# Kernel tuning notes

Measured on AMD Instinct MI355X. Metric: run time of the kernel, lower is better.

The kernel has to match this reference:

```python
"""Hybrid autoregressive decoder trunk: DEPTH post-norm (DeepNorm) layers.

Layer i uses token mixer (i mod 2) alone:
  even layers: short gated convolution mixer  y = W_out(B * conv3(C * h)),  [B|C|h] = x W_in
  odd layers : gated DeltaNet linear attention (one combined q/k/v/z/beta/a projection,
               causal width-4 depthwise conv + SiLU on q/k/v, L2-normalised q/k,
               per-head data-dependent decay, chunked delta rule, gated RMSNorm, W_out)
Every layer is followed by a dense SwiGLU channel mixer. Each sub-layer is applied as
  x <- LayerNorm(alpha * x + f(x)),  alpha = (2*DEPTH)^(1/4).

Input : x (BATCH, SEQ, D_MODEL) float32 plus per-layer parameters (stacked per mixer type).
Output: (BATCH, SEQ, D_MODEL).
"""
import jax
import jax.numpy as jnp
from jax import lax
import numpy as np

D_MODEL = 2048
BATCH = 2
SEQ = 8192
DEPTH = 4

N_MIXERS = 2
SC_KERNEL = 3
DN_HEAD_DIM = 128
DN_KEY_HEADS = D_MODEL // DN_HEAD_DIM
DN_VALUE_HEADS = 2 * DN_KEY_HEADS
DN_KEY_DIM = DN_KEY_HEADS * DN_HEAD_DIM
DN_VALUE_DIM = DN_VALUE_HEADS * DN_HEAD_DIM
DN_QKV_DIM = 2 * DN_KEY_DIM + DN_VALUE_DIM
DN_PROJ_DIM = DN_QKV_DIM + DN_VALUE_DIM + 2 * DN_VALUE_HEADS
DN_CONV_KERNEL = 4
DN_CHUNK = 64
FFN_HIDDEN = -(-8 * D_MODEL // (3 * 256)) * 256
DEEPNORM_ALPHA = (2 * DEPTH) ** 0.25
DEEPNORM_BETA = (8 * DEPTH) ** -0.25
LN_EPS = 1e-5
RMS_EPS = 1e-6
N_SC_LAYERS = (DEPTH + 1) // 2
N_DN_LAYERS = DEPTH // 2


def layer_norm(x, gain, bias):
    xf = x.astype(jnp.float32)
    mu = jnp.mean(xf, -1, keepdims=True)
    var = jnp.mean(jnp.square(xf - mu), -1, keepdims=True)
    return ((xf - mu) * lax.rsqrt(var + LN_EPS) * gain + bias).astype(x.dtype)


def l2_normalize(t):
    return t * lax.rsqrt(jnp.sum(t * t, -1, keepdims=True) + RMS_EPS)


def causal_depthwise_conv(u, w):
    k = w.shape[0]
    s = u.shape[1]
    u_pad = jnp.pad(u, ((0, 0), (k - 1, 0), (0, 0)))
    out = u_pad[:, 0:s] * w[0]
    for j in range(1, k):
        out = out + u_pad[:, j:j + s] * w[j]
    return out


def short_conv_mixer(x, w_in, conv_w, w_out):
    proj = x @ w_in
    gate_b = proj[..., :D_MODEL]
    gate_c = proj[..., D_MODEL:2 * D_MODEL]
    h = proj[..., 2 * D_MODEL:]
    y = causal_depthwise_conv(gate_c * h, conv_w)
    return (gate_b * y) @ w_out


def chunk_gated_delta_rule(q, k, v, beta, g):
    b, s, h, dk = q.shape
    dv = v.shape[-1]
    c = DN_CHUNK
    n = s // c

    def blocks(t):
        return t.reshape(b, n, c, h, -1).transpose(0, 3, 1, 2, 4)

    q, k, v = blocks(q), blocks(k), blocks(v)
    beta = blocks(beta[..., None])[..., 0]
    g = lax.cumsum(blocks(g[..., None])[..., 0], axis=3)
    causal = jnp.tril(jnp.ones((c, c), dtype=bool))
    strict = jnp.tril(jnp.ones((c, c), dtype=bool), -1)
    decay = jnp.exp(jnp.where(causal, g[..., :, None] - g[..., None, :], -jnp.inf))
    k_beta = k * beta[..., None]
    v_beta = v * beta[..., None]
    a_kk = jnp.where(strict, jnp.einsum('bhncd,bhnmd->bhncm', k_beta, k) * decay, 0.0) + jnp.eye(c, dtype=q.dtype)
    rhs = jnp.concatenate([v_beta, k_beta * jnp.exp(g)[..., None]], axis=-1)
    sol = lax.linalg.triangular_solve(a_kk, rhs, left_side=True, lower=True)
    u = sol[..., :dv]
    w = sol[..., dv:]
    a_qk = jnp.einsum('bhncd,bhnmd->bhncm', q, k) * decay
    q_dec = q * jnp.exp(g)[..., None]
    k_tail = k * jnp.exp(g[..., -1:] - g)[..., None]
    chunk_decay = jnp.exp(g[..., -1])

    def step(state, inp):
        qd, kt, uc, wc, aqk, cd = inp
        v_new = uc - jnp.einsum('bhck,bhkv->bhcv', wc, state)
        o = jnp.einsum('bhck,bhkv->bhcv', qd, state) + jnp.einsum('bhcm,bhmv->bhcv', aqk, v_new)
        state = state * cd[..., None, None] + jnp.einsum('bhck,bhcv->bhkv', kt, v_new)
        return state, o

    xs = (jnp.moveaxis(q_dec, 2, 0), jnp.moveaxis(k_tail, 2, 0), jnp.moveaxis(u, 2, 0),
          jnp.moveaxis(w, 2, 0), jnp.moveaxis(a_qk, 2, 0), jnp.moveaxis(chunk_decay, 2, 0))
    _, o = lax.scan(step, jnp.zeros((b, h, dk, dv), q.dtype), xs)
    return o.transpose(1, 0, 3, 2, 4).reshape(b, s, h, dv)


def gated_deltanet(x, w_in, conv_w, a_log, dt_bias, norm_w, w_out):
    b, s, _ = x.shape
    proj = x @ w_in
    o1 = DN_QKV_DIM
    o2 = o1 + DN_VALUE_DIM
    o3 = o2 + DN_VALUE_HEADS
    qkv = proj[..., :o1]
    z = proj[..., o1:o2]
    beta_raw = proj[..., o2:o3]
    a_raw = proj[..., o3:]
    qkv = jax.nn.silu(causal_depthwise_conv(qkv, conv_w)).astype(jnp.float32)
    q = qkv[..., :DN_KEY_DIM].reshape(b, s, DN_KEY_HEADS, DN_HEAD_DIM)
    k = qkv[..., DN_KEY_DIM:2 * DN_KEY_DIM].reshape(b, s, DN_KEY_HEADS, DN_HEAD_DIM)
    v = qkv[..., 2 * DN_KEY_DIM:].reshape(b, s, DN_VALUE_HEADS, DN_HEAD_DIM)
    rep = DN_VALUE_HEADS // DN_KEY_HEADS
    q = jnp.repeat(l2_normalize(q) * (DN_HEAD_DIM ** -0.5), rep, axis=2)
    k = jnp.repeat(l2_normalize(k), rep, axis=2)
    beta = jax.nn.sigmoid(beta_raw.astype(jnp.float32))
    g = -jnp.exp(a_log.astype(jnp.float32)) * jax.nn.softplus(
        a_raw.astype(jnp.float32) + dt_bias.astype(jnp.float32))
    o = chunk_gated_delta_rule(q, k, v, beta, g)
    o = o * lax.rsqrt(jnp.mean(jnp.square(o), -1, keepdims=True) + RMS_EPS) * norm_w.astype(jnp.float32)
    o = o * jax.nn.silu(z.astype(jnp.float32).reshape(b, s, DN_VALUE_HEADS, DN_HEAD_DIM))
    return o.reshape(b, s, DN_VALUE_DIM).astype(x.dtype) @ w_out


def swiglu(x, w_gate_up, w_down):
    gu = x @ w_gate_up
    return (jax.nn.silu(gu[..., :FFN_HIDDEN]) * gu[..., FFN_HIDDEN:]) @ w_down


def setup_inputs(seed: int = 0) -> dict:
    key = jax.random.key(seed)
    ks = jax.random.split(key, 16)

    def normal(k, shape, scale):
        return jax.random.normal(k, shape, jnp.float32) * scale

    dt = jnp.exp(jax.random.uniform(ks[7], (N_DN_LAYERS, DN_VALUE_HEADS), jnp.float32,
                                    np.log(1e-3), np.log(1e-1)))
    return {
        'x': normal(ks[0], (BATCH, SEQ, D_MODEL), 1.0),
        'sc_w_in': normal(ks[1], (N_SC_LAYERS, D_MODEL, 3 * D_MODEL), D_MODEL ** -0.5),
        'sc_conv_w': normal(ks[2], (N_SC_LAYERS, SC_KERNEL, D_MODEL), SC_KERNEL ** -0.5),
        'sc_w_out': normal(ks[3], (N_SC_LAYERS, D_MODEL, D_MODEL), DEEPNORM_BETA * D_MODEL ** -0.5),
        'dn_w_in': normal(ks[4], (N_DN_LAYERS, D_MODEL, DN_PROJ_DIM), D_MODEL ** -0.5),
        'dn_conv_w': normal(ks[5], (N_DN_LAYERS, DN_CONV_KERNEL, DN_QKV_DIM), DN_CONV_KERNEL ** -0.5),
        'dn_a_log': jnp.log(jax.random.uniform(ks[6], (N_DN_LAYERS, DN_VALUE_HEADS), jnp.float32, 1.0, 16.0)),
        'dn_dt_bias': dt + jnp.log(-jnp.expm1(-dt)),
        'dn_norm_w': 1.0 + normal(ks[8], (N_DN_LAYERS, DN_HEAD_DIM), 0.01),
        'dn_w_out': normal(ks[9], (N_DN_LAYERS, DN_VALUE_DIM, D_MODEL), DEEPNORM_BETA * DN_VALUE_DIM ** -0.5),
        'ffn_w_gate_up': normal(ks[10], (DEPTH, D_MODEL, 2 * FFN_HIDDEN), D_MODEL ** -0.5),
        'ffn_w_down': normal(ks[11], (DEPTH, FFN_HIDDEN, D_MODEL), DEEPNORM_BETA * FFN_HIDDEN ** -0.5),
        'ln_gain': 1.0 + normal(ks[12], (DEPTH, 2, D_MODEL), 0.02),
        'ln_bias': normal(ks[13], (DEPTH, 2, D_MODEL), 0.02),
    }


def reference(x, sc_w_in, sc_conv_w, sc_w_out, dn_w_in, dn_conv_w, dn_a_log, dn_dt_bias,
              dn_norm_w, dn_w_out, ffn_w_gate_up, ffn_w_down, ln_gain, ln_bias):
    for i in range(DEPTH):
        j = i // N_MIXERS
        if i % N_MIXERS == 0:
            h = short_conv_mixer(x, sc_w_in[j], sc_conv_w[j], sc_w_out[j])
        else:
            h = gated_deltanet(x, dn_w_in[j], dn_conv_w[j], dn_a_log[j], dn_dt_bias[j],
                               dn_norm_w[j], dn_w_out[j])
        x = layer_norm(DEEPNORM_ALPHA * x + h, ln_gain[i, 0], ln_bias[i, 0])
        x = layer_norm(DEEPNORM_ALPHA * x + swiglu(x, ffn_w_gate_up[i], ffn_w_down[i]),
                       ln_gain[i, 1], ln_bias[i, 1])
    return x
```

## Files before the change

### kernel.hip

```cpp
#include <hip/hip_runtime.h>
#include <cstdio>
#include <cstdint>
namespace pg8 {
#define PG8_LAS __attribute__((address_space(3)))
typedef unsigned short bf16_t;
typedef short bf16x8 __attribute__((ext_vector_type(8)));
typedef float f32x4 __attribute__((ext_vector_type(4)));
typedef unsigned u32x4 __attribute__((ext_vector_type(4)));
constexpr int BM = 256, BK = 64, HALF = 128, HTB = HALF * BK * 2  , STAGE_BYTES = 8 * HTB, NXCD = 8, WGM = 8;

__host__ __device__ __forceinline__ int lds_byte(int r, int c) { const int st = (r >> 4) * 2 + (c >> 5), rr = r & 15, cc = c & 31, ob = rr * 64 + cc * 2; return st * 1024 + (ob ^ (((ob >> 9) & 1) << 5)); }
__host__ __device__ __forceinline__ void stage_rc(int b, int& R, int& C) { const int st = b / 1024, sb = b % 1024, swz = sb ^ (((sb >> 9) & 1) << 5); R = (st >> 1) * 16 + swz / 64; C = (st & 1) * 32 + (swz % 64) / 2; }
__host__ __device__ __forceinline__ int perm32(int rho) { const int n = rho >> 4, i = rho & 15; return 8 * (i >> 2) + 4 * n + (i & 3); }

struct Unit { int pm, pn; };
struct Gemm { const bf16_t* A; const bf16_t* Bt; int M, N, K; };

struct StaticOrder {
    int nM, nN, nwg, G, c;
    __host__ __device__ void init(int M, int N, int G_, int c_) { nM = M / BM; nN = N / BM; nwg = nM * nN; G = G_; c = c_; }
    __host__ __device__ bool next(int i, Unit& u) const {
        const long L = (long)i * G + c; if (L >= nwg) return false;
        int wgid = (int)L; { const int q = nwg / NXCD, r = nwg % NXCD, xcd = wgid % NXCD, off = wgid / NXCD; wgid = (xcd < r ? xcd * (q + 1) : r * (q + 1) + (xcd - r) * q) + off; }
        const int nig = WGM * nN, gid = wgid / nig, fm = gid * WGM, gsz = (nM - fm) < WGM ? (nM - fm) : WGM;
// ... 285 lines not shown
    }
    nloc = mine > 0u ? mine : 1u; nx = cnt > 0u ? cnt : 1u;
}

__device__ __forceinline__ void xcd_barrier(const XcdBarrier& b) {
    asm volatile("s_waitcnt vmcnt(0)" ::: "memory");
    __syncthreads();
    if (threadIdx.x == 0) {
        unsigned* bar = b.bar;
        __builtin_amdgcn_s_waitcnt(0);
        unsigned nloc = b.st[0], nx = b.st[1];
        if (nloc == 0u) { xcd_barrier_complete(bar, b.x, nloc, nx); b.st[0] = nloc; b.st[1] = nx; }
        const unsigned old = xb_add(&bar[XB_XSUB(b.x)], 1u);
        const unsigned gen = old / nloc;
        if (old + 1u == (gen + 1u) * nloc) {
            __builtin_amdgcn_fence(__ATOMIC_RELEASE, "agent");
            asm volatile("s_waitcnt vmcnt(0)" ::: "memory");
            const unsigned og = xb_add(&bar[XB_TOP], 1u);
            const unsigned tg = og / nx;
            if (og + 1u == (tg + 1u) * nx) xb_add(&bar[XB_TOPGEN], 1u);
            else XB_SPIN(xb_ld(&bar[XB_TOPGEN]) == tg, bar);
            __builtin_amdgcn_fence(__ATOMIC_ACQUIRE, "agent");
            xb_add(&bar[XB_XGEN(b.x)], 1u);
            asm volatile("s_waitcnt vmcnt(0)" ::: "memory");
        } else {
            XB_SPIN(xb_ld(&bar[XB_XGEN(b.x)]) == gen, bar);
            __builtin_amdgcn_fence(__ATOMIC_ACQUIRE, "agent");
            asm volatile("s_waitcnt vmcnt(0)" ::: "memory");
        }
    }
    __syncthreads();
}

__device__ __forceinline__ float wave_sum(float v) {
#pragma unroll
    for (int o = 1; o < 64; o <<= 1) v += __shfl_xor(v, o);
    return v;
}
__device__ __forceinline__ float sum16(float v) {
    v += __shfl_xor(v, 1); v += __shfl_xor(v, 2); v += __shfl_xor(v, 4); v += __shfl_xor(v, 8);
    return v;
}
template <int CTRL> __device__ __forceinline__ float dppf(float v) { return __builtin_bit_cast(float, __builtin_amdgcn_update_dpp(0, __builtin_bit_cast(int, v), CTRL, 0xF, 0xF, false)); }
__device__ __forceinline__ float rowsum16(float v) {
    v += dppf<0x128>(v); v += dppf<0x124>(v); v += dppf<0x122>(v); v += dppf<0x121>(v);
    return v;
}
__device__ __forceinline__ void unpack8(const v4u w, float (&f)[8]) {
    f[0] = bf_lo(w.x); f[1] = bf_hi(w.x); f[2] = bf_lo(w.y); f[3] = bf_hi(w.y); f[4] = bf_lo(w.z); f[5] = bf_hi(w.z); f[6] = bf_lo(w.w); f[7] = bf_hi(w.w);
}
__device__ __forceinline__ v4u pack8(const float (&f)[8]) { v4u o; o.x = pk2(f[0], f[1]); o.y = pk2(f[2], f[3]); o.z = pk2(f[4], f[5]); o.w = pk2(f[6], f[7]); return o; }

__device__ __forceinline__ void p0_transpose_item(const float* W, int ldw, int src_col0, bf16* WT, int K, int dst_row0, int k0, LAS float* scr, int lane) {
#pragma unroll 8
    for (int i = 0; i < 32; ++i) { const int kk = 2 * i + (lane >> 5); scr[kk * 33 + (lane & 31)] = W[(size_t)(k0 + kk) * ldw + src_col0 + (lane & 31)]; }
    LDS_WAIT(); asm volatile("" ::: "memory");
    const int c = lane & 7;
#pragma unroll
    for (int j = 0; j < 4; ++j) { const int n = (lane >> 3) + 8 * j; const LAS float* s = scr + (8 * c) * 33 + n;
        v4u o; o.x = pk2(s[0 * 33], s[1 * 33]); o.y = pk2(s[2 * 33], s[3 * 33]); o.z = pk2(s[4 * 33], s[5 * 33]); o.w = pk2(s[6 * 33], s[7 * 33]);
        *(GAS v4u*)(WT + (size_t)(dst_row0 + n) * K + k0 + 8 * c) = o; }
    LDS_WAIT(); asm volatile("" ::: "memory");
}

struct Ptrs {
    const float *x, *sc_w_in, *sc_conv_w, *sc_w_out, *dn_w_in, *dn_conv_w, *dn_a_log, *dn_dt_bias, *dn_norm_w, *dn_w_out, *ffn_gu, *ffn_down, *ln_gain, *ln_bias;
    float* out; unsigned char* ws;
};

__device__ __forceinline__ void p0_prologue(const Ptrs& P, LAS unsigned char* lds, int gw, int NGW, int wave, int lane) {
    LAS float* scr = (LAS float*)(lds + RING_OFF + wave * 16384);
    constexpr int I_SCIN = 32 * 192, I_SCOUT = 32 * 64, I_DNIN = 32 * 384, I_BA = 32 * 2, I_DNOUT = 64 * 64, I_GU = 32 * 352, I_DOWN = 88 * 64;
    constexpr int NITEMS = 2 * (I_SCIN + I_SCOUT + I_DNIN + I_BA + I_DNOUT) + 4 * (I_GU + I_DOWN);
    for (int it = gw; it < NITEMS; it += NGW) {
        int r = it; const float* W; int ldw, K, nblk, mode; bf16* WT; int layer;
        if (r < 2 * I_SCIN) { layer = r / I_SCIN; r -= layer * I_SCIN; W = P.sc_w_in + (size_t)layer * DM * 3 * DM; ldw = 3 * DM; K = DM; nblk = 192; mode = 1; WT = (bf16*)(P.ws + WS_W_SCIN) + (size_t)layer * 3 * DM * DM; }
        else { r -= 2 * I_SCIN;
        if (r < 2 * I_SCOUT) { layer = r / I_SCOUT; r -= layer * I_SCOUT; W = P.sc_w_out + (size_t)layer * DM * DM; ldw = DM; K = DM; nblk = 64; mode = 0; WT = (bf16*)(P.ws + WS_W_SCOUT) + (size_t)layer * DM * DM; }
        else { r -= 2 * I_SCOUT;
        if (r < 2 * I_DNIN) { layer = r / I_DNIN; r -= layer * I_DNIN; W = P.dn_w_in + (size_t)layer * DM * DNP; ldw = DNP; K = DM; nblk = 384; mode = 0; WT = (bf16*)(P.ws + WS_W_DNIN) + (size_t)layer * DNP_MAIN * DM; }
        else { r -= 2 * I_DNIN;
        if (r < 2 * I_BA) { layer = r / I_BA; r -= layer * I_BA; W = P.dn_w_in + (size_t)layer * DM * DNP; ldw = DNP; K = DM; nblk = 2; mode = 3; WT = (bf16*)(P.ws + WS_W_BA) + (size_t)layer * 64 * DM; }
        else { r -= 2 * I_BA;
        if (r < 2 * I_DNOUT) { layer = r / I_DNOUT; r -= layer * I_DNOUT; W = P.dn_w_out + (size_t)layer * VDIM * DM; ldw = DM; K = VDIM; nblk = 64; mode = 0; WT = (bf16*)(P.ws + WS_W_DNOUT) + (size_t)layer * DM * VDIM; }
        else { r -= 2 * I_DNOUT;
        if (r < 4 * I_GU) { layer = r / I_GU; r -= layer * I_GU; W = P.ffn_gu + (size_t)layer * DM * 2 * FF; ldw = 2 * FF; K = DM; nblk = 352; mode = 2; WT = (bf16*)(P.ws + WS_W_GU) + (size_t)layer * 2 * FF * DM; }
        else { r -= 4 * I_GU; layer = r / I_DOWN; r -= layer * I_DOWN; W = P.ffn_down + (size_t)layer * FF * DM; ldw = DM; K = FF; nblk = 64; mode = 0; WT = (bf16*)(P.ws + WS_W_DOWN) + (size_t)layer * DM * FF; } } } } } }
        const int kb = r / nblk, nb = r % nblk, n0 = 32 * nb;
        int src;
        if (mode == 0) src = n0;
        else if (mode == 1) { if (n0 < DM) src = n0; else { const int n2 = n0 - DM; src = DM + ((n2 >> 7) & 1) * DM + (n2 >> 8) * 128 + (n2 & 127); } }
        else if (mode == 2) src = ((n0 >> 7) & 1) * FF + (n0 >> 8) * 128 + (n0 & 127);
        else src = DNP_MAIN + n0;
        p0_transpose_item(W, ldw, src, WT, K, n0, 64 * kb, scr, lane);
    }
    bf16* XB = (bf16*)(P.ws + WS_XB);
    for (int m = gw; m < M; m += NGW) {
        const GAS f32x4* xr = (const GAS f32x4*)(P.x + (size_t)m * DM) + lane;
        GAS v2u* o8 = (GAS v2u*)(XB + (size_t)m * DM) + lane;
#pragma unroll
        for (int j = 0; j < 8; ++j) { const f32x4 v = xr[64 * j]; v2u o; o.x = pk2(v.x, v.y); o.y = pk2(v.z, v.w); o8[64 * j] = o; }
    }
}

__device__ __forceinline__ void ln_phase(const float* xin, const bf16* H, const float* gain, const float* bias, float* xout, bf16* XB, int gw, int NGW, int lane) {
    f32x4 g[8], bb[8];
#pragma unroll
    for (int j = 0; j < 8; ++j) { g[j] = ((const GAS f32x4*)gain)[lane + 64 * j]; bb[j] = ((const GAS f32x4*)bias)[lane + 64 * j]; }
// ... 12 lines not shown
        GAS f32x4* xo = (GAS f32x4*)(xout + (size_t)m * DM) + lane;
        GAS v2u* bo = (GAS v2u*)(XB + (size_t)m * DM) + lane;
#pragma unroll
        for (int j = 0; j < 8; ++j) { const f32x4 o = v[j] * rstd * g[j] + bb[j]; xo[64 * j] = o; v2u w; w.x = pk2(o.x, o.y); w.y = pk2(o.z, o.w); bo[64 * j] = w; }
    }
}

__device__ __forceinline__ void sc_conv_phase(const bf16* GB, const bf16* CU, const float* cw  , bf16* A2, int gt, int NGT) {
    constexpr int RB = 16, NCG = DM / 8, NITEMS = (M / RB) * NCG;
    for (int it = gt; it < NITEMS; it += NGT) {
        const int cgp = it % NCG, rb = it / NCG, c0 = cgp * 8, r0 = rb * RB;
        float w0[8], w1[8], w2[8];
#pragma unroll
        for (int e = 0; e < 8; e += 4) { const f32x4 a = *(const GAS f32x4*)(cw + c0 + e), b = *(const GAS f32x4*)(cw + DM + c0 + e), c = *(const GAS f32x4*)(cw + 2 * DM + c0 + e);
            w0[e] = a.x; w0[e + 1] = a.y; w0[e + 2] = a.z; w0[e + 3] = a.w; w1[e] = b.x; w1[e + 1] = b.y; w1[e + 2] = b.z; w1[e + 3] = b.w; w2[e] = c.x; w2[e + 1] = c.y; w2[e + 2] = c.z; w2[e + 3] = c.w; }
        float um2[8], um1[8];
        const bool first = (r0 % SEQ) == 0;
        if (first) {
#pragma unroll
            for (int e = 0; e < 8; ++e) { um2[e] = 0.f; um1[e] = 0.f; } }
        else { unpack8(*(const GAS v4u*)(CU + (size_t)(r0 - 2) * DM + c0), um2); unpack8(*(const GAS v4u*)(CU + (size_t)(r0 - 1) * DM + c0), um1); }
#pragma unroll 4
        for (int r = 0; r < RB; ++r) {
            float u0[8], gb[8], o[8];
            unpack8(*(const GAS v4u*)(CU + (size_t)(r0 + r) * DM + c0), u0);
            unpack8(*(const GAS v4u*)(GB + (size_t)(r0 + r) * DM + c0), gb);
#pragma unroll
            for (int e = 0; e < 8; ++e) { o[e] = gb[e] * (w0[e] * um2[e] + w1[e] * um1[e] + w2[e] * u0[e]); um2[e] = um1[e]; um1[e] = u0[e]; }
            *(GAS v4u*)(A2 + (size_t)(r0 + r) * DM + c0) = pack8(o);
        }
    }
}

__device__ __forceinline__ void dn_pre_phase(const bf16* QKVr, const float* cw  , bf16* QC, bf16* KC, bf16* VC, const float* BA, const float* a_log, const float* dt_bias, float* BETA, float* DEC, float* GL,
                                             int gw, int NGW, int lane, int gt, int NGT) {
    constexpr int RB = 8, NCG = QKV / 512, NITEMS = (M / RB) * NCG;
    for (int it = gw; it < NITEMS; it += NGW) {
        const int cgp = it % NCG, rb = it / NCG, c0 = cgp * 512 + lane * 8, r0 = rb * RB;
        float w[4][8];
#pragma unroll
        for (int j = 0; j < 4; ++j)
#pragma unroll
            for (int e = 0; e < 8; e += 4) { const f32x4 a = *(const GAS f32x4*)(cw + (size_t)j * QKV + c0 + e); w[j][e] = a.x; w[j][e + 1] = a.y; w[j][e + 2] = a.z; w[j][e + 3] = a.w; }
        float h3[8], h2[8], h1[8];
        const bool first = (r0 % SEQ) == 0;
        if (first) {
#pragma unroll
            for (int e = 0; e < 8; ++e) { h3[e] = 0.f; h2[e] = 0.f; h1[e] = 0.f; } }
        else { unpack8(*(const GAS v4u*)(QKVr + (size_t)(r0 - 3) * QKV + c0), h3); unpack8(*(const GAS v4u*)(QKVr + (size_t)(r0 - 2) * QKV + c0), h2); unpack8(*(const GAS v4u*)(QKVr + (size_t)(r0 - 1) * QKV + c0), h1); }
        bf16* dst; int ldd, cd; float qs = 1.f; bool norm;
        if (c0 < KDIM) { dst = QC; ldd = KDIM; cd = c0; norm = true; qs = 0.08838834764831845f; }
        else if (c0 < 2 * KDIM) { dst = KC; ldd = KDIM; cd = c0 - KDIM; norm = true; }
        else { dst = VC; ldd = VDIM; cd = c0 - 2 * KDIM; norm = false; }
#pragma unroll 2
        for (int r = 0; r < RB; ++r) {
            float u0[8], o[8]; float ss = 0.f;
            unpack8(*(const GAS v4u*)(QKVr + (size_t)(r0 + r) * QKV + c0), u0);
#pragma unroll
            for (int e = 0; e < 8; ++e) { const float c = w[0][e] * h3[e] + w[1][e] * h2[e] + w[2][e] * h1[e] + w[3][e] * u0[e]; o[e] = silu_f(c); ss += o[e] * o[e]; h3[e] = h2[e]; h2[e] = h1[e]; h1[e] = u0[e]; }
            if (norm) { ss = sum16(ss); const float sc = qs / sqrtf(ss + RMS_EPS);
#pragma unroll
                for (int e = 0; e < 8; ++e) o[e] *= sc; }
            *(GAS v4u*)(dst + (size_t)(r0 + r) * ldd + cd) = pack8(o);
        }
    }
    for (int i = gt; i < M * HV; i += NGT) {
        const int hv = i & (HV - 1), row = i >> 5;
        const float br = BA[(size_t)row * 64 + hv], ar = BA[(size_t)row * 64 + HV + hv];
        const float xx = ar + dt_bias[hv];
        const float sp = fmaxf(xx, 0.f) + log1pf(__expf(-fabsf(xx)));
        const float gg = -__expf(a_log[hv]) * sp;
        BETA[i] = 1.f / (1.f + __expf(-br));
        DEC[i] = __expf(gg);
        GL[i] = gg;
    }
}

__device__ __forceinline__ void ba_phase(const bf16* XB, const bf16* Wba, float* BA, LAS unsigned char* lds, int unit, int wave, int lane) {
    const int mt = wave & 1, nt = (wave >> 1) & 1, kh = wave >> 2, r = lane & 31, h = lane >> 5;
    const bf16* ap = XB + (size_t)(unit * 64 + mt * 32 + r) * DM + kh * 1024 + 8 * h;
    const bf16* bp = Wba + (size_t)(nt * 32 + r) * DM + kh * 1024 + 8 * h;
    f32x16 acc = {};
#pragma unroll 8
    for (int ks = 0; ks < 64; ++ks) {
        const bf16x8 a = *(const GAS bf16x8*)(ap + ks * 16), b = *(const GAS bf16x8*)(bp + ks * 16);
        acc = __builtin_amdgcn_mfma_f32_32x32x16_bf16(a, b, acc, 0, 0, 0);
    }
    LAS float* red = (LAS float*)(lds + RING_OFF);
    if (kh == 1) {
#pragma unroll
        for (int i = 0; i < 16; ++i) red[((wave - 4) * 16 + i) * 64 + lane] = acc[i]; }
    __syncthreads();
    if (kh == 0) {
#pragma unroll
        for (int i = 0; i < 16; ++i) { const float v = acc[i] + red[(wave * 16 + i) * 64 + lane];
            const int row = unit * 64 + mt * 32 + (i & 3) + 8 * (i >> 2) + 4 * h;
            BA[(size_t)row * 64 + nt * 32 + r] = v; } }
    __syncthreads();
}

__device__ __forceinline__ void dn_naive_phase(const bf16* QC, const bf16* KC, const bf16* VC, const float* BETA, const float* DEC, float* O, LAS unsigned char* lds, int unit, int tid) {
    constexpr int CT = 32, NCH = SEQ / CT;
    constexpr int BUF = 16384 + 16384 + 4096 + 256;
    const int bh = unit >> 2, vq = unit & 3, b = bh >> 5, hv = bh & 31, hk = hv >> 1;
    const int vl = tid >> 4, p = tid & 15;
    LAS float* ob = (LAS float*)(lds + 2 * BUF);
    const size_t row0 = (size_t)b * SEQ;
    const int lr = tid >> 4, lp = tid & 15;
    const bf16* qsrc = QC + (row0 + lr) * KDIM + hk * HD + lp * 8;
    const bf16* ksrc = KC + (row0 + lr) * KDIM + hk * HD + lp * 8;
// ... 61 lines not shown
        *(LAS v4u*)(lds + PL_K + rm_addr(row, p * 8)) = kv;
        const unsigned kw[4] = {kv.x, kv.y, kv.z, kv.w};
#pragma unroll
        for (int e2 = 0; e2 < 8; ++e2) *(LAS unsigned short*)(lds + PL_KT + kt_addr(p * 8 + e2, row)) = (unsigned short)((kw[e2 >> 1] >> ((e2 & 1) * 16)) & 0xffffu); }
#pragma unroll
    for (int e = 0; e < 4; ++e) { const int id = tid + 512 * e, row = id >> 5, p = id & 31;
        const v4u vv = *(const GAS v4u*)(VC + (tok0 + row) * VDIM + hk * 2 * HD + p * 8);
        *(LAS v4u*)(lds + PL_V + (p >> 4) * 16384 + row * 256 + (p & 15) * 16) = vv; }
    if (wave < 2) { const int hv = 2 * hk + wave; const size_t gi = (tok0 + lane) * HV + hv; const float bt = BETA[gi]; float gc = GL[gi];
#pragma unroll
        for (int o = 1; o < 64; o <<= 1) { const float t = __shfl_up(gc, o); if (lane >= o) gc += t; }
        const float gl = __shfl(gc, 63);
        betl[wave * 64 + lane] = bt; gcl_[wave * 64 + lane] = gc; const float eg = __expf(gc);
        facl[(wave * 2 + 0) * 64 + lane] = bt; facl[(wave * 2 + 1) * 64 + lane] = bt * eg;
        float* sc = SC + ((size_t)(b * HV + hv) * 128 + chunk) * 256;
        sc[lane] = eg; sc[64 + lane] = __expf(gl - gc); if (lane == 0) sc[128] = __expf(gl); }
    LDS_WAIT(); __syncthreads();
    {   f32x16 acc = {};
        if (wave < 4) { const int tc = wave >> 1, tm = wave & 1;
#pragma unroll
            for (int ks = 0; ks < 8; ++ks) { const bf16x8 a = *(const LAS bf16x8*)(lds + PL_K + rm_addr(32 * tc + r, 16 * ks + 8 * h)), bb = *(const LAS bf16x8*)(lds + PL_K + rm_addr(32 * tm + r, 16 * ks + 8 * h));
                acc = __builtin_amdgcn_mfma_f32_32x32x16_bf16(a, bb, acc, 0, 0, 0); }
#pragma unroll
            for (int hvl = 0; hvl < 2; ++hvl) { const int m = 32 * tm + r; const float gm = gcl_[hvl * 64 + m];
#pragma unroll
                for (int rho = 0; rho < 16; ++rho) { const int c = 32 * tc + rowof(rho, h); const float e = __expf(fminf(gcl_[hvl * 64 + c] - gm, 0.f));
                    const float val = (c > m) ? betl[hvl * 64 + c] * acc[rho] * e : 0.f;
                    *(LAS float*)(lds + PL_A + hvl * 16384 + (c * 64 + m) * 4) = val; } }
        } else { const int tm = (wave - 4) >> 1, tcp = (wave - 4) & 1;
#pragma unroll
            for (int ks = 0; ks < 8; ++ks) { const bf16x8 a = *(const LAS bf16x8*)(lds + PL_K + rm_addr(32 * tm + r, 16 * ks + 8 * h)), bb = *(const LAS bf16x8*)(lds + PL_Q + rm_addr(32 * tcp + r, 16 * ks + 8 * h));
                acc = __builtin_amdgcn_mfma_f32_32x32x16_bf16(a, bb, acc, 0, 0, 0); }
#pragma unroll
            for (int hvl = 0; hvl < 2; ++hvl) { const int cp = 32 * tcp + r; const float gp = gcl_[hvl * 64 + cp]; float val[16];
#pragma unroll
                for (int rho = 0; rho < 16; ++rho) { const int m = 32 * tm + rowof(rho, h); const float e = __expf(fminf(gp - gcl_[hvl * 64 + m], 0.f)); val[rho] = (cp >= m) ? acc[rho] * e : 0.f; }
                bf16* dst = AQKf + ((size_t)(b * HV + 2 * hk + hvl) * 128 + chunk) * 4096 + ((tcp * 2 + tm) * 2) * 512 + lane * 8;
                v4u w0, w1; w0.x = pk2(val[0], val[1]); w0.y = pk2(val[2], val[3]); w0.z = pk2(val[4], val[5]); w0.w = pk2(val[6], val[7]);
                w1.x = pk2(val[8], val[9]); w1.y = pk2(val[10], val[11]); w1.z = pk2(val[12], val[13]); w1.w = pk2(val[14], val[15]);
                *(GAS v4u*)dst = w0; *(GAS v4u*)(dst + 512) = w1; } }
#pragma unroll
        for (int e = 0; e < 2; ++e) { const int f = 2 * wave + e;
            { const int t = f >> 3, i = (f >> 1) & 3, s = f & 1, row = 32 * t + r, col0 = 32 * i + 16 * s + 4 * h;
              const v2u lo = *(const LAS v2u*)(lds + PL_Q + rm_addr(row, col0)), hi = *(const LAS v2u*)(lds + PL_Q + rm_addr(row, col0 + 8));
              *(GAS v4u*)(Qf + ki * 8192 + f * 512 + lane * 8) = (v4u){lo.x, lo.y, hi.x, hi.y}; }
            { const int i = f >> 2, t = (f >> 1) & 1, s = f & 1, d = 32 * i + r, c0 = 32 * t + 16 * s + 4 * h;
              const v2u lo = *(const LAS v2u*)(lds + PL_KT + kt_addr(d, c0)), hi = *(const LAS v2u*)(lds + PL_KT + kt_addr(d, c0 + 8));
              *(GAS v4u*)(Kf + ki * 8192 + f * 512 + lane * 8) = (v4u){lo.x, lo.y, hi.x, hi.y}; } }
    }
    LDS_WAIT(); __syncthreads();
    {   const int hvl = wave >> 2, q4 = wave & 3; const bool isw = q4 >= 2; const int col = 64 * (q4 & 1) + lane;
        const LAS float* Am = (const LAS float*)(lds + PL_A + hvl * 16384);
        const LAS float* fc = facl + (hvl * 2 + (isw ? 1 : 0)) * 64;
        float X[64];
#pragma unroll
        for (int i = 0; i < 64; ++i) {
            const int sa = isw ? (PL_K + rm_addr(i, col)) : (PL_V + hvl * 16384 + i * 256 + col * 2);
            float acc = fc[i] * __uint_as_float((unsigned)(*(const LAS unsigned short*)(lds + sa)) << 16);
#pragma unroll
            for (int j0 = 0; j0 < i; j0 += 4) { const f32x4 a = *(const LAS f32x4*)(Am + i * 64 + j0);
                acc -= a.x * X[j0]; if (j0 + 1 < i) acc -= a.y * X[j0 + 1]; if (j0 + 2 < i) acc -= a.z * X[j0 + 2]; if (j0 + 3 < i) acc -= a.w * X[j0 + 3]; }
            X[i] = acc; }
        const size_t ci = (size_t)(b * HV + 2 * hk + hvl) * 128 + chunk;
        if (!isw) { const int jd = col >> 5, dl = col & 31;
#pragma unroll
            for (int t = 0; t < 2; ++t)
#pragma unroll
                for (int hh = 0; hh < 2; ++hh) { v4u w0, w1;
                    w0.x = pk2(X[32 * t + rowof(0, hh)], X[32 * t + rowof(1, hh)]); w0.y = pk2(X[32 * t + rowof(2, hh)], X[32 * t + rowof(3, hh)]); w0.z = pk2(X[32 * t + rowof(4, hh)], X[32 * t + rowof(5, hh)]); w0.w = pk2(X[32 * t + rowof(6, hh)], X[32 * t + rowof(7, hh)]);
                    w1.x = pk2(X[32 * t + rowof(8, hh)], X[32 * t + rowof(9, hh)]); w1.y = pk2(X[32 * t + rowof(10, hh)], X[32 * t + rowof(11, hh)]); w1.z = pk2(X[32 * t + rowof(12, hh)], X[32 * t + rowof(13, hh)]); w1.w = pk2(X[32 * t + rowof(14, hh)], X[32 * t + rowof(15, hh)]);
                    bf16* dst = Uf + ci * 8192 + (size_t)(((jd * 2 + t) * 64 + hh * 32 + dl) * 16);
                    *(GAS v4u*)dst = w0; *(GAS v4u*)(dst + 8) = w1; }
        } else {
#pragma unroll
            for (int i = 0; i < 64; ++i) *(LAS unsigned short*)(lds + PL_WST + hvl * 16384 + rm_addr(i, col)) = bf1(X[i]);
        }
    }
    LDS_WAIT(); __syncthreads();
#pragma unroll
    for (int e = 0; e < 4; ++e) { const int idx = wave * 4 + e, hvl = idx >> 4, f = idx & 15, t = f >> 3, i = (f >> 1) & 3, s = f & 1, row = 32 * t + r, col0 = 32 * i + 16 * s + 4 * h;
        const v2u lo = *(const LAS v2u*)(lds + PL_WST + hvl * 16384 + rm_addr(row, col0)), hi = *(const LAS v2u*)(lds + PL_WST + hvl * 16384 + rm_addr(row, col0 + 8));
        *(GAS v4u*)(Wf + ((size_t)(b * HV + 2 * hk + hvl) * 128 + chunk) * 8192 + f * 512 + lane * 8) = (v4u){lo.x, lo.y, hi.x, hi.y}; }
    LDS_WAIT(); __syncthreads();
}

__device__ __forceinline__ void dn_scan_phase(const bf16* Wf, const bf16* Qf, const bf16* Kf, const bf16* AQKf, const bf16* Uf, const float* SC, float* O, LAS unsigned char* lds, int unit, int wave, int lane) {
    constexpr int BUFB = 58368, NST = SEQ / 64;
    const int bh = unit >> 2, jd = unit & 3, b = bh >> 5, hv = bh & 31, hk = hv >> 1;
    const size_t ci0 = (size_t)(b * HV + hv) * 128, ki0 = (size_t)(b * HK + hk) * 128;
    const int r = lane & 31, h = lane >> 5;
    if (wave > 0) {
        const bf16* src; size_t stride;
        if (wave <= 2) { src = Wf + ci0 * 8192 + (wave - 1) * 4096; stride = 8192; }
        else if (wave <= 4) { src = Qf + ki0 * 8192 + (wave - 3) * 4096; stride = 8192; }
        else if (wave <= 6) { src = Kf + ki0 * 8192 + (wave - 5) * 4096; stride = 8192; }
        else { src = AQKf + ci0 * 4096; stride = 4096; }
        src += lane * 8;
        const float* ssrc = SC + ci0 * 256 + lane * 4;
        const int dofs = (wave - 1) * 8192 + lane * 16;
        v4u R[8]; f32x4 Rs = {0.f, 0.f, 0.f, 0.f};
#pragma unroll
        for (int e = 0; e < 8; ++e) R[e] = *(const GAS v4u*)(src + e * 512);
        if (wave == 1) Rs = *(const GAS f32x4*)ssrc;
#pragma unroll
        for (int e = 0; e < 8; ++e) *(LAS v4u*)(lds + dofs + e * 1024) = R[e];
        if (wave == 1) *(LAS f32x4*)(lds + 57344 + lane * 16) = Rs;
#pragma unroll
        for (int e = 0; e < 8; ++e) R[e] = *(const GAS v4u*)(src + stride + e * 512);
        if (wave == 1) Rs = *(const GAS f32x4*)(ssrc + 256);
        for (int n = 0; n < NST; ++n) {
            LDS_WAIT(); __builtin_amdgcn_s_barrier(); asm volatile("" ::: "memory");
            if (n + 1 < NST) { LAS unsigned char* bp = lds + ((n + 1) & 1) * BUFB;
#pragma unroll
                for (int e = 0; e < 8; ++e) *(LAS v4u*)(bp + dofs + e * 1024) = R[e];
                if (wave == 1) *(LAS f32x4*)(bp + 57344 + lane * 16) = Rs; }
            if (n + 2 < NST) { const bf16* sp = src + (size_t)(n + 2) * stride;
#pragma unroll
                for (int e = 0; e < 8; ++e) R[e] = *(const GAS v4u*)(sp + e * 512);
                if (wave == 1) Rs = *(const GAS f32x4*)(ssrc + (size_t)(n + 2) * 256); }
        }
    } else {
        f32x16 S0 = {}, S1 = {}, S2 = {}, S3 = {};
        const bf16* usrc = Uf + ci0 * 8192 + (size_t)((jd * 2) * 64 + lane) * 16;
        v4u un[4];
        un[0] = *(const GAS v4u*)usrc; un[1] = *(const GAS v4u*)(usrc + 8); un[2] = *(const GAS v4u*)(usrc + 1024); un[3] = *(const GAS v4u*)(usrc + 1032);
        float* obase = O + ((size_t)b * SEQ) * VDIM + hv * HD + jd * 32 + r;
#define MF(a, bq, c) __builtin_amdgcn_mfma_f32_32x32x16_bf16(a, bq, c, 0, 0, 0)
#define FRAG(off) (*(const LAS bf16x8*)(bp + (off) + lane * 16))
#define PK8(V, s) __builtin_bit_cast(bf16x8, (v4u){pk2(V[8 * (s) + 0], V[8 * (s) + 1]), pk2(V[8 * (s) + 2], V[8 * (s) + 3]), pk2(V[8 * (s) + 4], V[8 * (s) + 5]), pk2(V[8 * (s) + 6], V[8 * (s) + 7])})
        for (int n = 0; n < NST; ++n) {
            LDS_WAIT(); __builtin_amdgcn_s_barrier(); asm volatile("" ::: "memory");
            const LAS unsigned char* bp = lds + (n & 1) * BUFB;
            const v4u u0 = un[0], u1 = un[1], u2 = un[2], u3 = un[3];
            if (n + 1 < NST) { const bf16* up = usrc + (size_t)(n + 1) * 8192; un[0] = *(const GAS v4u*)up; un[1] = *(const GAS v4u*)(up + 8); un[2] = *(const GAS v4u*)(up + 1024); un[3] = *(const GAS v4u*)(up + 1032); }
            const bf16x8 Sb00 = PK8(S0, 0), Sb01 = PK8(S0, 1), Sb10 = PK8(S1, 0), Sb11 = PK8(S1, 1), Sb20 = PK8(S2, 0), Sb21 = PK8(S2, 1), Sb30 = PK8(S3, 0), Sb31 = PK8(S3, 1);
            f32x16 P0 = {}, P1 = {};
            P0 = MF(FRAG(0 * 1024), Sb00, P0); P1 = MF(FRAG(8 * 1024), Sb00, P1);
            P0 = MF(FRAG(1 * 1024), Sb01, P0); P1 = MF(FRAG(9 * 1024), Sb01, P1);
            P0 = MF(FRAG(2 * 1024), Sb10, P0); P1 = MF(FRAG(10 * 1024), Sb10, P1);
            P0 = MF(FRAG(3 * 1024), Sb11, P0); P1 = MF(FRAG(11 * 1024), Sb11, P1);
            P0 = MF(FRAG(4 * 1024), Sb20, P0); P1 = MF(FRAG(12 * 1024), Sb20, P1);
            P0 = MF(FRAG(5 * 1024), Sb21, P0); P1 = MF(FRAG(13 * 1024), Sb21, P1);
            P0 = MF(FRAG(6 * 1024), Sb30, P0); P1 = MF(FRAG(14 * 1024), Sb30, P1);
            P0 = MF(FRAG(7 * 1024), Sb31, P0); P1 = MF(FRAG(15 * 1024), Sb31, P1);
            float V0[16], V1[16], E0[16], E1[16];
            { float uu[8]; unpack8(u0, uu);
#pragma unroll
              for (int e = 0; e < 8; ++e) V0[e] = uu[e] - P0[e];
              unpack8(u1, uu);
#pragma unroll
              for (int e = 0; e < 8; ++e) V0[8 + e] = uu[e] - P0[8 + e];
              unpack8(u2, uu);
#pragma unroll
              for (int e = 0; e < 8; ++e) V1[e] = uu[e] - P1[e];
              unpack8(u3, uu);
#pragma unroll
              for (int e = 0; e < 8; ++e) V1[8 + e] = uu[e] - P1[8 + e]; }
            const LAS float* scl = (const LAS float*)(bp + 57344);
#pragma unroll
            for (int g = 0; g < 4; ++g) { const f32x4 k0 = *(const LAS f32x4*)(scl + 64 + 8 * g + 4 * h), k1 = *(const LAS f32x4*)(scl + 64 + 32 + 8 * g + 4 * h);
                E0[4 * g + 0] = V0[4 * g + 0] * k0.x; E0[4 * g + 1] = V0[4 * g + 1] * k0.y; E0[4 * g + 2] = V0[4 * g + 2] * k0.z; E0[4 * g + 3] = V0[4 * g + 3] * k0.w;
                E1[4 * g + 0] = V1[4 * g + 0] * k1.x; E1[4 * g + 1] = V1[4 * g + 1] * k1.y; E1[4 * g + 2] = V1[4 * g + 2] * k1.z; E1[4 * g + 3] = V1[4 * g + 3] * k1.w; }
            const bf16x8 Vb00 = PK8(V0, 0), Vb01 = PK8(V0, 1), Vb10 = PK8(V1, 0), Vb11 = PK8(V1, 1);
            const bf16x8 Ve00 = PK8(E0, 0), Ve01 = PK8(E0, 1), Ve10 = PK8(E1, 0), Ve11 = PK8(E1, 1);
            const size_t orow = (size_t)n * 64;
#pragma unroll
            for (int tp = 0; tp < 2; ++tp) {
                f32x16 oa = {};
                oa = MF(FRAG(16384 + (tp * 8 + 0) * 1024), Sb00, oa); oa = MF(FRAG(16384 + (tp * 8 + 1) * 1024), Sb01, oa);
                oa = MF(FRAG(16384 + (tp * 8 + 2) * 1024), Sb10, oa); oa = MF(FRAG(16384 + (tp * 8 + 3) * 1024), Sb11, oa);
                oa = MF(FRAG(16384 + (tp * 8 + 4) * 1024), Sb20, oa); oa = MF(FRAG(16384 + (tp * 8 + 5) * 1024), Sb21, oa);
                oa = MF(FRAG(16384 + (tp * 8 + 6) * 1024), Sb30, oa); oa = MF(FRAG(16384 + (tp * 8 + 7) * 1024), Sb31, oa);
#pragma unroll
                for (int g = 0; g < 4; ++g) { const f32x4 e4 = *(const LAS f32x4*)(scl + 32 * tp + 8 * g + 4 * h);
                    oa[4 * g + 0] *= e4.x; oa[4 * g + 1] *= e4.y; oa[4 * g + 2] *= e4.z; oa[4 * g + 3] *= e4.w; }
                oa = MF(FRAG(49152 + (tp * 4 + 0) * 1024), Vb00, oa); oa = MF(FRAG(49152 + (tp * 4 + 1) * 1024), Vb01, oa);
                if (tp == 1) { oa = MF(FRAG(49152 + (tp * 4 + 2) * 1024), Vb10, oa); oa = MF(FRAG(49152 + (tp * 4 + 3) * 1024), Vb11, oa); }
#pragma unroll
                for (int rho = 0; rho < 16; ++rho) obase[(orow + 32 * tp + rowof(rho, h)) * VDIM] = oa[rho];
            }
            const float cd = scl[128];
            S0 = S0 * cd; S1 = S1 * cd; S2 = S2 * cd; S3 = S3 * cd;
            S0 = MF(FRAG(32768 + 0 * 1024), Ve00, S0); S0 = MF(FRAG(32768 + 1 * 1024), Ve01, S0); S0 = MF(FRAG(32768 + 2 * 1024), Ve10, S0); S0 = MF(FRAG(32768 + 3 * 1024), Ve11, S0);
            S1 = MF(FRAG(32768 + 4 * 1024), Ve00, S1); S1 = MF(FRAG(32768 + 5 * 1024), Ve01, S1); S1 = MF(FRAG(32768 + 6 * 1024), Ve10, S1); S1 = MF(FRAG(32768 + 7 * 1024), Ve11, S1);
            S2 = MF(FRAG(32768 + 8 * 1024), Ve00, S2); S2 = MF(FRAG(32768 + 9 * 1024), Ve01, S2); S2 = MF(FRAG(32768 + 10 * 1024), Ve10, S2); S2 = MF(FRAG(32768 + 11 * 1024), Ve11, S2);
            S3 = MF(FRAG(32768 + 12 * 1024), Ve00, S3); S3 = MF(FRAG(32768 + 13 * 1024), Ve01, S3); S3 = MF(FRAG(32768 + 14 * 1024), Ve10, S3); S3 = MF(FRAG(32768 + 15 * 1024), Ve11, S3);
        }
#undef MF
#undef FRAG
#undef PK8
    }
    LDS_WAIT(); __syncthreads();
}

__device__ __forceinline__ void dn_gnorm_phase(const float* O, const bf16* Z, const float* nw, bf16* A3, int gw, int NGW, int lane) {
    constexpr int NCG = VDIM / 512, NITEMS = M * NCG;
    float wv[8];
    { const f32x4 a = *(const GAS f32x4*)(nw + (lane & 15) * 8), b = *(const GAS f32x4*)(nw + (lane & 15) * 8 + 4); wv[0] = a.x; wv[1] = a.y; wv[2] = a.z; wv[3] = a.w; wv[4] = b.x; wv[5] = b.y; wv[6] = b.z; wv[7] = b.w; }
    for (int it = gw; it < NITEMS; it += NGW) {
        const int cgp = it % NCG, row = it / NCG, c0 = cgp * 512 + lane * 8;
        const f32x4 a = *(const GAS f32x4*)(O + (size_t)row * VDIM + c0), b = *(const GAS f32x4*)(O + (size_t)row * VDIM + c0 + 4);
        float z[8]; unpack8(*(const GAS v4u*)(Z + (size_t)row * VDIM + c0), z);
        float o[8] = {a.x, a.y, a.z, a.w, b.x, b.y, b.z, b.w};
        float ss = 0.f;
#pragma unroll
        for (int e = 0; e < 8; ++e) ss += o[e] * o[e];
        ss = sum16(ss);
        const float rs = 1.f / sqrtf(ss * (1.f / HD) + RMS_EPS);
#pragma unroll
        for (int e = 0; e < 8; ++e) o[e] = o[e] * rs * wv[e] * silu_f(z[e]);
        *(GAS v4u*)(A3 + (size_t)row * VDIM + c0) = pack8(o);
    }
}

struct Args { const float* in[14]; float* out; unsigned char* ws; int ph_lo, ph_hi, li, pad; };
__device__ __forceinline__ unsigned long long ptab_get(LAS unsigned char* lds, int i) {
    volatile LAS unsigned* p = (volatile LAS unsigned*)(lds + PTAB_OFF) + 2 * i;
    const unsigned lo = __builtin_amdgcn_readfirstlane(p[0]), hi = __builtin_amdgcn_readfirstlane(p[1]);
    return ((unsigned long long)hi << 32) | lo;
}
#ifndef REP_MASK
#define REP_MASK 0
#endif
#define REPS(t) for (int rep_ = 0; rep_ < 1 + ((REP_MASK >> (t)) & 1); ++rep_)
#define PIN(i) ((const float*)ptab_get(lds, (i)))
#define POUT ((float*)ptab_get(lds, 14))
#define PWS ((unsigned char*)ptab_get(lds, 15))
#define LOCAL_IDS int tid = threadIdx.x; asm volatile("" : "+v"(tid)); const int lane = tid & 63, wave = __builtin_amdgcn_readfirstlane(tid >> 6); const int G = gridDim.x, bx = blockIdx.x; \
    const int vcu = (G % 8 == 0) ? (bx % 8) * (G / 8) + bx / 8 : bx; const int gw = vcu * NWAVES + wave, NGW = G * NWAVES, gt = vcu * (NWAVES * 64) + tid, NGT = G * NWAVES * 64; \
    unsigned char* const ws = PWS; (void)lane; (void)gw; (void)NGW; (void)gt; (void)NGT; (void)ws
__global__ void __launch_bounds__(NWAVES * 64, 2) fwd(Args args) {
    extern __shared__ __attribute__((aligned(16))) unsigned char lds_raw[];
    LAS unsigned char* lds = (LAS unsigned char*)lds_raw;
    volatile LAS unsigned* MISC = (volatile LAS unsigned*)(lds + MISC_OFF);
    for (int u = threadIdx.x; u < (LDS_BYTES - LDSCTL_OFF) / 4; u += NWAVES * 64) ((LAS unsigned*)(lds + LDSCTL_OFF))[u] = 0u;
    __syncthreads();
    if (threadIdx.x == 0) {
        LAS unsigned long long* pt = (LAS unsigned long long*)(lds + PTAB_OFF);
#pragma unroll
        for (int i = 0; i < 14; ++i) pt[i] = (unsigned long long)args.in[i];
        pt[14] = (unsigned long long)args.out; pt[15] = (unsigned long long)args.ws;
    }
    __syncthreads();
    if (threadIdx.x == 0) { LAS unsigned* pw = (LAS unsigned*)(lds + PTAB_OFF) + 32; pw[0] = (unsigned)args.ph_lo; pw[1] = (unsigned)args.ph_hi; }
    if (!MK_PER_PHASE) (void)xcd_barrier_post((unsigned*)(args.ws + WS_CTL) + CW_BAR, MISC + 8);
    __syncthreads();
#define PH_LO ((int)__builtin_amdgcn_readfirstlane(((volatile LAS unsigned*)(lds + PTAB_OFF))[32]))
#define PH_HI ((int)__builtin_amdgcn_readfirstlane(((volatile LAS unsigned*)(lds + PTAB_OFF))[33]))
#define IN(k) (PH_LO <= (k) && (k) < PH_HI)
#define SEAM(k) do { if (!MK_PER_PHASE) { if (IN(k) && IN((k) + 1)) { XcdBarrier bar_; bar_.bar = (unsigned*)(PWS + WS_CTL) + CW_BAR; bar_.x = xb_xcc_id(); bar_.st = MISC + 8; xcd_barrier(bar_); } } } while (0)

// ... 116 lines not shown
```

Before: 10.05 ms.

## Batch global loads and prefetch LDS rows across several DeltaNet phases

Several independent latency-hiding changes. The weight transpose and QKV conv phases now issue all global loads up front before use. The triangular solve prefetches the next A row from LDS into a double-buffered register array and splits the dot product across four accumulators. The chunk-state loader uses two register sets so that loads run two stages ahead. The gated-norm loop is unrolled by four. Together these raise register pressure, which may lower occupancy, and the split accumulators change floating-point summation order.

```diff
diff --git a/kernel.hip b/kernel.hip
--- a/kernel.hip
+++ b/kernel.hip
@@ -361,8 +361,11 @@
 __device__ __forceinline__ v4u pack8(const float (&f)[8]) { v4u o; o.x = pk2(f[0], f[1]); o.y = pk2(f[2], f[3]); o.z = pk2(f[4], f[5]); o.w = pk2(f[6], f[7]); return o; }
 
 __device__ __forceinline__ void p0_transpose_item(const float* W, int ldw, int src_col0, bf16* WT, int K, int dst_row0, int k0, LAS float* scr, int lane) {
-#pragma unroll 8
-    for (int i = 0; i < 32; ++i) { const int kk = 2 * i + (lane >> 5); scr[kk * 33 + (lane & 31)] = W[(size_t)(k0 + kk) * ldw + src_col0 + (lane & 31)]; }
+    float tv[32];
+#pragma unroll
+    for (int i = 0; i < 32; ++i) tv[i] = W[(size_t)(k0 + 2 * i + (lane >> 5)) * ldw + src_col0 + (lane & 31)];
+#pragma unroll
+    for (int i = 0; i < 32; ++i) scr[(2 * i + (lane >> 5)) * 33 + (lane & 31)] = tv[i];
     LDS_WAIT(); asm volatile("" ::: "memory");
     const int c = lane & 7;
 #pragma unroll
@@ -481,10 +484,13 @@
         if (c0 < KDIM) { dst = QC; ldd = KDIM; cd = c0; norm = true; qs = 0.08838834764831845f; }
         else if (c0 < 2 * KDIM) { dst = KC; ldd = KDIM; cd = c0 - KDIM; norm = true; }
         else { dst = VC; ldd = VDIM; cd = c0 - 2 * KDIM; norm = false; }
-#pragma unroll 2
+        v4u rowv[RB];
+#pragma unroll
+        for (int r = 0; r < RB; ++r) rowv[r] = *(const GAS v4u*)(QKVr + (size_t)(r0 + r) * QKV + c0);
+#pragma unroll
         for (int r = 0; r < RB; ++r) {
             float u0[8], o[8]; float ss = 0.f;
-            unpack8(*(const GAS v4u*)(QKVr + (size_t)(r0 + r) * QKV + c0), u0);
+            unpack8(rowv[r], u0);
 #pragma unroll
             for (int e = 0; e < 8; ++e) { const float c = w[0][e] * h3[e] + w[1][e] * h2[e] + w[2][e] * h1[e] + w[3][e] * u0[e]; o[e] = silu_f(c); ss += o[e] * o[e]; h3[e] = h2[e]; h2[e] = h1[e]; h1[e] = u0[e]; }
             if (norm) { ss = sum16(ss); const float sc = qs / sqrtf(ss + RMS_EPS);
@@ -652,15 +658,22 @@
     {   const int hvl = wave >> 2, q4 = wave & 3; const bool isw = q4 >= 2; const int col = 64 * (q4 & 1) + lane;
         const LAS float* Am = (const LAS float*)(lds + PL_A + hvl * 16384);
         const LAS float* fc = facl + (hvl * 2 + (isw ? 1 : 0)) * 64;
-        float X[64];
+        float X[64]; f32x4 ar[2][16];
+        ar[1][0] = *(const LAS f32x4*)(Am + 64);
 #pragma unroll
         for (int i = 0; i < 64; ++i) {
             const int sa = isw ? (PL_K + rm_addr(i, col)) : (PL_V + hvl * 16384 + i * 256 + col * 2);
-            float acc = fc[i] * __uint_as_float((unsigned)(*(const LAS unsigned short*)(lds + sa)) << 16);
-#pragma unroll
-            for (int j0 = 0; j0 < i; j0 += 4) { const f32x4 a = *(const LAS f32x4*)(Am + i * 64 + j0);
-                acc -= a.x * X[j0]; if (j0 + 1 < i) acc -= a.y * X[j0 + 1]; if (j0 + 2 < i) acc -= a.z * X[j0 + 2]; if (j0 + 3 < i) acc -= a.w * X[j0 + 3]; }
-            X[i] = acc; }
+            const float rv = __uint_as_float((unsigned)(*(const LAS unsigned short*)(lds + sa)) << 16), fv = fc[i];
+            if (i + 1 < 64) {
+#pragma unroll
+                for (int c = 0; c < (i + 1 + 3) / 4; ++c) ar[(i + 1) & 1][c] = *(const LAS f32x4*)(Am + (i + 1) * 64 + 4 * c); }
+            __builtin_amdgcn_sched_barrier(0);
+            float acc = fv * rv, acc1 = 0.f, acc2 = 0.f, acc3 = 0.f;
+#pragma unroll
+            for (int j0 = 0; j0 < i; j0 += 4) { const f32x4 a = ar[i & 1][j0 >> 2];
+                acc -= a.x * X[j0]; if (j0 + 1 < i) acc1 -= a.y * X[j0 + 1]; if (j0 + 2 < i) acc2 -= a.z * X[j0 + 2]; if (j0 + 3 < i) acc3 -= a.w * X[j0 + 3]; }
+            X[i] = (acc + acc1) + (acc2 + acc3);
+            __builtin_amdgcn_sched_barrier(0); }
         const size_t ci = (size_t)(b * HV + 2 * hk + hvl) * 128 + chunk;
         if (!isw) { const int jd = col >> 5, dl = col & 31;
 #pragma unroll
@@ -698,33 +711,27 @@
         src += lane * 8;
         const float* ssrc = SC + ci0 * 256 + lane * 4;
         const int dofs = (wave - 1) * 8192 + lane * 16;
-        v4u R[8]; f32x4 Rs = {0.f, 0.f, 0.f, 0.f};
-#pragma unroll
-        for (int e = 0; e < 8; ++e) R[e] = *(const GAS v4u*)(src + e * 512);
-        if (wave == 1) Rs = *(const GAS f32x4*)ssrc;
-#pragma unroll
-        for (int e = 0; e < 8; ++e) *(LAS v4u*)(lds + dofs + e * 1024) = R[e];
-        if (wave == 1) *(LAS f32x4*)(lds + 57344 + lane * 16) = Rs;
-#pragma unroll
-        for (int e = 0; e < 8; ++e) R[e] = *(const GAS v4u*)(src + stride + e * 512);
-        if (wave == 1) Rs = *(const GAS f32x4*)(ssrc + 256);
-        for (int n = 0; n < NST; ++n) {
+        v4u RA[8], RB[8]; f32x4 RsA = {0.f, 0.f, 0.f, 0.f}, RsB = {0.f, 0.f, 0.f, 0.f};
+#define LD_SET(R, Rs, st) do { const bf16* sp_ = src + (size_t)(st) * stride; _Pragma("unroll") for (int e = 0; e < 8; ++e) R[e] = *(const GAS v4u*)(sp_ + e * 512); if (wave == 1) Rs = *(const GAS f32x4*)(ssrc + (size_t)(st) * 256); } while (0)
+#define ST_SET(R, Rs, st) do { LAS unsigned char* bp_ = lds + ((st) & 1) * BUFB; _Pragma("unroll") for (int e = 0; e < 8; ++e) *(LAS v4u*)(bp_ + dofs + e * 1024) = R[e]; if (wave == 1) *(LAS f32x4*)(bp_ + 57344 + lane * 16) = Rs; } while (0)
+        LD_SET(RA, RsA, 0); ST_SET(RA, RsA, 0);
+        LD_SET(RA, RsA, 1); LD_SET(RB, RsB, 2);
+        for (int n = 0; n < NST; n += 2) {
             LDS_WAIT(); __builtin_amdgcn_s_barrier(); asm volatile("" ::: "memory");
-            if (n + 1 < NST) { LAS unsigned char* bp = lds + ((n + 1) & 1) * BUFB;
-#pragma unroll
-                for (int e = 0; e < 8; ++e) *(LAS v4u*)(bp + dofs + e * 1024) = R[e];
-                if (wave == 1) *(LAS f32x4*)(bp + 57344 + lane * 16) = Rs; }
-            if (n + 2 < NST) { const bf16* sp = src + (size_t)(n + 2) * stride;
-#pragma unroll
-                for (int e = 0; e < 8; ++e) R[e] = *(const GAS v4u*)(sp + e * 512);
-                if (wave == 1) Rs = *(const GAS f32x4*)(ssrc + (size_t)(n + 2) * 256); }
-        }
+            if (n + 1 < NST) ST_SET(RA, RsA, n + 1);
+            if (n + 3 < NST) LD_SET(RA, RsA, n + 3);
+            LDS_WAIT(); __builtin_amdgcn_s_barrier(); asm volatile("" ::: "memory");
+            if (n + 2 < NST) ST_SET(RB, RsB, n + 2);
+            if (n + 4 < NST) LD_SET(RB, RsB, n + 4);
+        }
+#undef LD_SET
+#undef ST_SET
     } else {
         f32x16 S0 = {}, S1 = {}, S2 = {}, S3 = {};
         const bf16* usrc = Uf + ci0 * 8192 + (size_t)((jd * 2) * 64 + lane) * 16;
         v4u un[4];
         un[0] = *(const GAS v4u*)usrc; un[1] = *(const GAS v4u*)(usrc + 8); un[2] = *(const GAS v4u*)(usrc + 1024); un[3] = *(const GAS v4u*)(usrc + 1032);
-        float* obase = O + ((size_t)b * SEQ) * VDIM + hv * HD + jd * 32 + r;
+        GAS float* obase = (GAS float*)(O + ((size_t)b * SEQ) * VDIM + hv * HD + jd * 32 + r);
 #define MF(a, bq, c) __builtin_amdgcn_mfma_f32_32x32x16_bf16(a, bq, c, 0, 0, 0)
 #define FRAG(off) (*(const LAS bf16x8*)(bp + (off) + lane * 16))
 #define PK8(V, s) __builtin_bit_cast(bf16x8, (v4u){pk2(V[8 * (s) + 0], V[8 * (s) + 1]), pk2(V[8 * (s) + 2], V[8 * (s) + 3]), pk2(V[8 * (s) + 4], V[8 * (s) + 5]), pk2(V[8 * (s) + 6], V[8 * (s) + 7])})
@@ -797,6 +804,7 @@
     constexpr int NCG = VDIM / 512, NITEMS = M * NCG;
     float wv[8];
     { const f32x4 a = *(const GAS f32x4*)(nw + (lane & 15) * 8), b = *(const GAS f32x4*)(nw + (lane & 15) * 8 + 4); wv[0] = a.x; wv[1] = a.y; wv[2] = a.z; wv[3] = a.w; wv[4] = b.x; wv[5] = b.y; wv[6] = b.z; wv[7] = b.w; }
+#pragma unroll 4
     for (int it = gw; it < NITEMS; it += NGW) {
         const int cgp = it % NCG, row = it / NCG, c0 = cgp * 512 + lane * 8;
         const f32x4 a = *(const GAS f32x4*)(O + (size_t)row * VDIM + c0), b = *(const GAS f32x4*)(O + (size_t)row * VDIM + c0 + 4);
```

After: 9.292 ms. -7.6%, faster.
